# Kernel optimization log

Measured on AMD Instinct MI355X. Metric: run time of the kernel, lower is better.

The kernel has to match this reference:

```python
import jax, jax.numpy as jnp
from jax import lax

D_MODEL = 1024
BATCH = 8
SEQ = 4096
DEPTH = 2

GRID_W = 64
CTX_LEN = 256
N_MIXERS = 2
N_RWKV = (DEPTH + 1) // 2
N_ATTN = DEPTH // 2
RWKV_HEAD = 64
RWKV_HEADS = D_MODEL // RWKV_HEAD
DECAY_LORA = 64
AAA_LORA = 64
GATE_LORA = 128
GN_EPS = 64e-5
ATTN_HEAD = 64
ATTN_HEADS = D_MODEL // ATTN_HEAD
KV_HEADS = 4
KV_GROUP = ATTN_HEADS // KV_HEADS
Q_BLOCK = 128
ROPE_THETA = 10000.0
D_FF = 4 * D_MODEL
NORM_EPS = 1e-6


def rms_norm(x, gain, eps=NORM_EPS):
    xf = x.astype(jnp.float32)
    y = xf * lax.rsqrt(jnp.mean(xf * xf, -1, keepdims=True) + eps)
    return (y * gain.astype(jnp.float32)).astype(x.dtype)


def modulate(h, shift, scale):
    return h * (1 + scale) + shift


def sqrelu_mlp(h, w1, w2):
    return jnp.square(jax.nn.relu(h @ w1)) @ w2


def grid_shift(x, rows):
    b, s, d = x.shape
    q = d // 4
    g = x.reshape(b, rows, GRID_W, d)
    left = jnp.pad(g[:, :, :-1, :q], ((0, 0), (0, 0), (1, 0), (0, 0)))
    right = jnp.pad(g[:, :, 1:, q:2 * q], ((0, 0), (0, 0), (0, 1), (0, 0)))
    up = jnp.pad(g[:, :-1, :, 2 * q:3 * q], ((0, 0), (1, 0), (0, 0), (0, 0)))
    down = jnp.pad(g[:, 1:, :, 3 * q:], ((0, 0), (0, 1), (0, 0), (0, 0)))
    return jnp.concatenate([left, right, up, down], -1).reshape(b, s, d)


def seq_shift(x):
    h = x.shape[-1] // 2
    prev = jnp.pad(x[:, :-1, :h], ((0, 0), (1, 0), (0, 0)))
    nxt = jnp.pad(x[:, 1:, h:], ((0, 0), (0, 1), (0, 0)))
    return jnp.concatenate([prev, nxt], -1)


def _wkv_step(state, inp):
    r, w, k, v, kk, bvec = inp
    sa = jnp.einsum('bhvk,bhk->bhv', state, -kk)
    state = state * w[:, :, None, :] + sa[..., None] * bvec[:, :, None, :] + v[..., None] * k[:, :, None, :]
    y = jnp.einsum('bhvk,bhk->bhv', state, r)
    return state, y


def wkv_scan(r, w, k, v, kk, bvec, state0, reverse):
    seqs = tuple(jnp.swapaxes(t, 0, 1) for t in (r, w, k, v, kk, bvec))
    state, y = lax.scan(_wkv_step, state0, seqs, reverse=reverse)
    return state, jnp.swapaxes(y, 0, 1)


def _rwkv_project(h, hs, mu, wr, wk, wv, w0, w1, w2, a0, a1, a2, g1, g2, k_k, k_a):
    b, t, d = h.shape
    hf = h.astype(jnp.float32)
    xx = hs.astype(jnp.float32) - hf
    xr, xw, xk, xv, xa, xg = [hf + xx * mu[j] for j in range(6)]
    split = lambda z: z.reshape(b, t, RWKV_HEADS, RWKV_HEAD)
    r = xr @ wr
    k = xk @ wk
    v = xv @ wv
    g = jax.nn.sigmoid(xg @ g1) @ g2
    kk = split(k * k_k)
    kk = kk * lax.rsqrt(jnp.sum(kk * kk, -1, keepdims=True) + 1e-12)
    dirs = []
    for dr in range(2):
        w_log = -jax.nn.softplus(-(w0[dr] + jnp.tanh(xw @ w1[dr]) @ w2[dr])) - 0.5
        decay = jnp.exp(-jnp.exp(w_log))
        a = jax.nn.sigmoid(a0[dr] + (xa @ a1[dr]) @ a2[dr])
        k_dir = k * (1 + (a - 1) * k_a)
        dirs.append((split(decay), split(k_dir), split(a)))
    return split(r), split(v), g, kk, dirs


def _rwkv_scans(p, init_f, init_b):
    r, v, g, kk, dirs = p
    (dec_f, k_f, a_f), (dec_b, k_b, a_b) = dirs
    s_f, y_f = wkv_scan(r, dec_f, k_f, v, kk, kk * a_f, init_f, False)
    s_b, y_b = wkv_scan(r, dec_b, k_b, v, kk, kk * a_b, init_b, True)
    return s_f, s_b, y_f + y_b


def _rwkv_readout(y, p, r_k, ln_w, ln_b, wo, out_dtype):
    r, v, g, kk, dirs = p
    b, t = y.shape[:2]
    mean = jnp.mean(y, -1, keepdims=True)
    var = jnp.mean(jnp.square(y - mean), -1, keepdims=True)
    yn = ((y - mean) * lax.rsqrt(var + GN_EPS)).reshape(b, t, D_MODEL) * ln_w + ln_b
    bonus = (jnp.sum(r * dirs[0][1] * r_k, -1, keepdims=True)
             + jnp.sum(r * dirs[1][1] * r_k, -1, keepdims=True)) * v
    out = (yn + bonus.reshape(b, t, D_MODEL)) * g
    return (out @ wo).astype(out_dtype)


def rwkv_mix(h_lat, h_ctx, rows, need_ctx, mu, wr, wk, wv, wo, w0, w1, w2, a0, a1, a2, g1, g2, k_k, k_a, r_k, ln_w, ln_b):
    pw = (mu, wr, wk, wv, w0, w1, w2, a0, a1, a2, g1, g2, k_k, k_a)
    zero = jnp.zeros((h_lat.shape[0], RWKV_HEADS, RWKV_HEAD, RWKV_HEAD), jnp.float32)
    p_ctx = _rwkv_project(h_ctx, seq_shift(h_ctx), *pw)
    s_f, s_b, y_ctx = _rwkv_scans(p_ctx, zero, zero)
    p_lat = _rwkv_project(h_lat, grid_shift(h_lat, rows), *pw)
    _, _, y_lat = _rwkv_scans(p_lat, s_f, s_b)
    o_lat = _rwkv_readout(y_lat, p_lat, r_k, ln_w, ln_b, wo, h_lat.dtype)
    o_ctx = _rwkv_readout(y_ctx, p_ctx, r_k, ln_w, ln_b, wo, h_ctx.dtype) if need_ctx else None
    return o_lat, o_ctx


def rope_2d_tables(n_tokens):
    t = jnp.arange(n_tokens)
    row = (t // GRID_W).astype(jnp.float32)
    col = (t % GRID_W).astype(jnp.float32)
    half = ATTN_HEAD // 2
    freqs = ROPE_THETA ** (-jnp.arange(0, half, 2, dtype=jnp.float32) / half)
    ang = jnp.stack([row[:, None] * freqs, col[:, None] * freqs], 0)
    return jnp.cos(ang), jnp.sin(ang)


def apply_rope_2d(x, cos, sin):
    half = ATTN_HEAD // 2
    quarter = half // 2
    outs = []
    for ax in range(2):
        xa = x[..., ax * half:(ax + 1) * half]
        x1, x2 = xa[..., :quarter], xa[..., quarter:]
        c = cos[ax][None, :, None, :]
        s = sin[ax][None, :, None, :]
        outs += [x1 * c - x2 * s, x2 * c + x1 * s]
    return jnp.concatenate(outs, -1)


def attn_mix(h_lat, h_ctx, cos, sin, need_ctx, wqkv, q_norm, k_norm, wo):
    nq = ATTN_HEADS * ATTN_HEAD
    nk = KV_HEADS * ATTN_HEAD
    scale = ATTN_HEAD ** -0.5

    def project(h):
        b, t, _ = h.shape
        qkv = h @ wqkv
        q = qkv[..., :nq].reshape(b, t, ATTN_HEADS, ATTN_HEAD)
        k = qkv[..., nq:nq + nk].reshape(b, t, KV_HEADS, ATTN_HEAD)
        v = qkv[..., nq + nk:].reshape(b, t, KV_HEADS, ATTN_HEAD)
        q = rms_norm(q, q_norm).astype(jnp.float32)
        k = rms_norm(k, k_norm).astype(jnp.float32)
        return q, k, v.astype(jnp.float32)

    ql, kl, vl = project(h_lat)
    ql = apply_rope_2d(ql, cos, sin)
    kl = apply_rope_2d(kl, cos, sin)
    qc, kc, vc = project(h_ctx)
    k_all = jnp.concatenate([kl, kc], 1)
    v_all = jnp.concatenate([vl, vc], 1)
    b, s = ql.shape[:2]
    nb = s // Q_BLOCK
    qb = ql.reshape(b, nb, Q_BLOCK, KV_HEADS, KV_GROUP, ATTN_HEAD).transpose(1, 0, 2, 3, 4, 5)

    def block(q):
        sc = jnp.einsum('bqkgd,bskd->bkgqs', q, k_all) * scale
        p = jax.nn.softmax(sc, -1)
        return jnp.einsum('bkgqs,bskd->bqkgd', p, v_all)

    o = lax.map(block, qb)
    o_lat = (o.transpose(1, 0, 2, 3, 4, 5).reshape(b, s, nq) @ wo).astype(h_lat.dtype)
    o_ctx = None
    if need_ctx:
        c_len = qc.shape[1]
        qg = qc.reshape(b, c_len, KV_HEADS, KV_GROUP, ATTN_HEAD)
        p = jax.nn.softmax(jnp.einsum('bqkgd,bskd->bkgqs', qg, kc) * scale, -1)
        oc = jnp.einsum('bkgqs,bskd->bqkgd', p, vc).reshape(b, c_len, nq)
        o_ctx = (oc @ wo).astype(h_ctx.dtype)
    return o_lat, o_ctx


def setup_inputs(seed: int = 0) -> dict:
    key = jax.random.key(seed)
    ks = iter(jax.random.split(key, 48))
    D = D_MODEL
    nrm = lambda shape, std: jax.random.normal(next(ks), shape, jnp.float32) * std
    uni = lambda shape, lo, hi: jax.random.uniform(next(ks), shape, jnp.float32, lo, hi)
    qkv_w = (ATTN_HEADS + 2 * KV_HEADS) * ATTN_HEAD
    return {
        "x": nrm((BATCH, SEQ, D), 1.0),
        "c": nrm((BATCH, D), 1.0),
        "ctx": nrm((BATCH, CTX_LEN, D), 1.0),
        "c_ctx": nrm((D,), 1.0),
        "w_mod": nrm((DEPTH, D, 6 * D), 0.5 * D ** -0.5),
        "b_mod": nrm((DEPTH, 6 * D), 0.01),
        "norm_mix": 1.0 + nrm((DEPTH, D), 0.05),
        "norm_mlp": 1.0 + nrm((DEPTH, D), 0.05),
        "mlp_w1": nrm((DEPTH, D, D_FF), D ** -0.5),
        "mlp_w2": nrm((DEPTH, D_FF, D), D_FF ** -0.5),
        "rwkv_mu": uni((N_RWKV, 6, D), 0.0, 1.0),
        "rwkv_wr": nrm((N_RWKV, D, D), D ** -0.5),
        "rwkv_wk": nrm((N_RWKV, D, D), D ** -0.5),
        "rwkv_wv": nrm((N_RWKV, D, D), D ** -0.5),
        "rwkv_wo": nrm((N_RWKV, D, D), D ** -0.5),
        "rwkv_w0": uni((N_RWKV, 2, D), -4.0, 1.0),
        "rwkv_w1": nrm((N_RWKV, 2, D, DECAY_LORA), D ** -0.5),
        "rwkv_w2": nrm((N_RWKV, 2, DECAY_LORA, D), 0.5 * DECAY_LORA ** -0.5),
        "rwkv_a0": nrm((N_RWKV, 2, D), 0.1),
        "rwkv_a1": nrm((N_RWKV, 2, D, AAA_LORA), D ** -0.5),
        "rwkv_a2": nrm((N_RWKV, 2, AAA_LORA, D), 0.5 * AAA_LORA ** -0.5),
        "rwkv_g1": nrm((N_RWKV, D, GATE_LORA), D ** -0.5),
        "rwkv_g2": nrm((N_RWKV, GATE_LORA, D), GATE_LORA ** -0.5),
        "rwkv_k_k": 0.85 + nrm((N_RWKV, D), 0.05),
        "rwkv_k_a": 1.0 + nrm((N_RWKV, D), 0.05),
        "rwkv_r_k": nrm((N_RWKV, RWKV_HEADS, RWKV_HEAD), 0.1),
        "rwkv_ln_w": 1.0 + nrm((N_RWKV, D), 0.05),
        "rwkv_ln_b": nrm((N_RWKV, D), 0.01),
        "attn_wqkv": nrm((N_ATTN, D, qkv_w), D ** -0.5),
        "attn_q_norm": 1.0 + nrm((N_ATTN, ATTN_HEAD), 0.05),
        "attn_k_norm": 1.0 + nrm((N_ATTN, ATTN_HEAD), 0.05),
        "attn_wo": nrm((N_ATTN, ATTN_HEADS * ATTN_HEAD, D), (ATTN_HEADS * ATTN_HEAD) ** -0.5),
        "final_norm": 1.0 + nrm((D,), 0.05),
    }


def reference(x, c, ctx, c_ctx, w_mod, b_mod, norm_mix, norm_mlp, mlp_w1, mlp_w2,
              rwkv_mu, rwkv_wr, rwkv_wk, rwkv_wv, rwkv_wo, rwkv_w0, rwkv_w1, rwkv_w2,
              rwkv_a0, rwkv_a1, rwkv_a2, rwkv_g1, rwkv_g2, rwkv_k_k, rwkv_k_a, rwkv_r_k,
              rwkv_ln_w, rwkv_ln_b, attn_wqkv, attn_q_norm, attn_k_norm, attn_wo, final_norm):
    s = x.shape[1]
    rows = s // GRID_W
    cos, sin = rope_2d_tables(s)
    sc = jax.nn.silu(c)
    scc = jax.nn.silu(c_ctx)
    xl, xc = x, ctx
    for i in range(DEPTH):
        j = i // N_MIXERS
        need_ctx = i < DEPTH - 1
        m_l = jnp.split(sc @ w_mod[i] + b_mod[i], 6, -1)
        m_c = jnp.split(scc @ w_mod[i] + b_mod[i], 6, -1)
        h_l = modulate(rms_norm(xl, norm_mix[i]), m_l[0][:, None], m_l[1][:, None])
        h_c = modulate(rms_norm(xc, norm_mix[i]), m_c[0], m_c[1])
        if i % N_MIXERS == 0:
            o_l, o_c = rwkv_mix(h_l, h_c, rows, need_ctx, rwkv_mu[j], rwkv_wr[j], rwkv_wk[j], rwkv_wv[j], rwkv_wo[j],
                                rwkv_w0[j], rwkv_w1[j], rwkv_w2[j], rwkv_a0[j], rwkv_a1[j], rwkv_a2[j],
                                rwkv_g1[j], rwkv_g2[j], rwkv_k_k[j], rwkv_k_a[j], rwkv_r_k[j],
                                rwkv_ln_w[j], rwkv_ln_b[j])
# ... rest of the reference not shown
```

## Files before the change

### kernel.hip

```cpp
#include <hip/hip_runtime.h>
#include <hip/hip_cooperative_groups.h>
#include <cstdint>
#include <cstring>
#include <cstdio>
namespace cg = cooperative_groups;

typedef unsigned short bf16_t;
typedef short bf16x8 __attribute__((ext_vector_type(8)));
typedef float f32x2 __attribute__((ext_vector_type(2)));
typedef float f32x4 __attribute__((ext_vector_type(4)));
typedef float f32x16 __attribute__((ext_vector_type(16)));
typedef __bf16 bf16x2_t __attribute__((ext_vector_type(2)));
#define DI __device__ __forceinline__

constexpr int D = 1024, NB = 8, SEQ = 4096, CTXL = 256;
constexpr int NL = NB * SEQ, NC = NB * CTXL, NT = NL + NC, DFF = 4096;
constexpr int NKEY = SEQ + CTXL;
constexpr int NTHREADS = 512;
constexpr int ROWB = 144;
constexpr int GEMM_STAGE = (256 + 128) * ROWB;
constexpr int LDS_BYTES = 131072 + 16;

struct TJob { const float* src; bf16_t* dst; int K, N, tstart, tiles_n; };

// ... 74 lines not shown
        xr[i] = *(const uint4*)(X + (size_t)tg * ldx + k0 + kc * 8);
        if (LERP) {
          int nb; bool valid;
          if (tok0 < NL) {
            const int s = tg & 4095, col = s & 63, rw = s >> 6, qd = k0 >> 8;
            if (qd == 0) { valid = col > 0; nb = tg - 1; }
            else if (qd == 1) { valid = col < 63; nb = tg + 1; }
            else if (qd == 2) { valid = rw > 0; nb = tg - 64; }
            else { valid = rw < 63; nb = tg + 64; }
          } else {
            const int s = (tg - NL) & 255;
            if (k0 < 512) { valid = s > 0; nb = tg - 1; }
            else { valid = s < 255; nb = tg + 1; }
          }
          if (valid) xn[i] = *(const uint4*)(X + (size_t)nb * ldx + k0 + kc * 8);
          else xn[i] = make_uint4(0, 0, 0, 0);
        }
      }
#pragma unroll
      for (int i = 0; i < 2; ++i) wr[i] = *(const uint4*)(W + (size_t)(f0 + 64 * i + (lrow & 32) + perm32(lrow & 31)) * ldw + k0 + kc * 8);
      if (LERP) { m0 = *(const float4*)(mu + k0 + kc * 8); m1 = *(const float4*)(mu + k0 + kc * 8 + 4); }
    }
    if (kt >= 0) {
      const char* xs = lds + (kt & 1) * GEMM_STAGE;
      const char* wsm = xs + 256 * ROWB;
#pragma unroll
      for (int ks = 0; ks < 2; ++ks) {
        bf16x8 wfr[4], xfr[4];
#pragma unroll
        for (int i = 0; i < 4; ++i) wfr[i] = *(const bf16x8*)(wsm + (wf * 64 + i * 16 + lr) * ROWB + ks * 64 + lq * 16);
#pragma unroll
        for (int i = 0; i < 4; ++i) xfr[i] = *(const bf16x8*)(xs + (wt * 64 + i * 16 + lr) * ROWB + ks * 64 + lq * 16);
#pragma unroll
        for (int fi = 0; fi < 4; ++fi)
#pragma unroll
          for (int ti = 0; ti < 4; ++ti) acc[fi][ti] = MFMA16(wfr[fi], xfr[ti], acc[fi][ti]);
      }
    }
    if (more) {
      char* xs = lds + ((kt + 1) & 1) * GEMM_STAGE;
      char* wsm = xs + 256 * ROWB;
#pragma unroll
      for (int i = 0; i < 4; ++i) {
        uint4 v = xr[i];
        if (LERP) {
          v.x = lerp2(xr[i].x, xn[i].x, m0.x, m0.y);
          v.y = lerp2(xr[i].y, xn[i].y, m0.z, m0.w);
          v.z = lerp2(xr[i].z, xn[i].z, m1.x, m1.y);
          v.w = lerp2(xr[i].w, xn[i].w, m1.z, m1.w);
        }
        *(uint4*)(xs + (lrow + 64 * i) * ROWB + kc * 16) = v;
      }
#pragma unroll
      for (int i = 0; i < 2; ++i) *(uint4*)(wsm + (lrow + 64 * i) * ROWB + kc * 16) = wr[i];
    }
    __syncthreads();
  }
}


namespace g256 {
constexpr int BK = 64, HALF = 128, HT = HALF * BK;
DI int lds_byte(int r, int c) { const int st = (r >> 4) * 2 + (c >> 5), rr = r & 15, cc = c & 31, ob = rr * 64 + cc * 2; return st * 1024 + (ob ^ (((ob >> 9) & 1) << 5)); }
DI void stage_rc(int b, int& R, int& C) { const int st = b / 1024, sb = b % 1024, swz = sb ^ (((sb >> 9) & 1) << 5); R = (st >> 1) * 16 + swz / 64; C = (st & 1) * 32 + (swz % 64) / 2; }
}
#define G_SA(b, h) (((b) * 2 + (h)) * 16384)
#define G_SB(b, h) ((4 + (b) * 2 + (h)) * 16384)
#define G_STAGEV(bufoff, gbase, vo) do { _Pragma("unroll") for (int _i = 0; _i < 2; ++_i) \
    __builtin_amdgcn_global_load_lds((const unsigned*)((const char*)(gbase) + (vo)[_i]), (__attribute__((address_space(3))) unsigned*)(lds + (bufoff) + ldsw + _i * 8192), 16, 0, 0); } while (0)
#define G_LDA(dst, b, h) do { _Pragma("unroll") for (int m = 0; m < 4; ++m) _Pragma("unroll") for (int k = 0; k < 2; ++k) \
    dst[m][k] = *(const __attribute__((address_space(3))) bf16x8*)(lds + G_SA(b, h) + aoff + m * 2048 + k * 1024); } while (0)
#define G_LDB(dst, b, h) do { _Pragma("unroll") for (int n = 0; n < 2; ++n) _Pragma("unroll") for (int k = 0; k < 2; ++k) \
    dst[n][k] = *(const __attribute__((address_space(3))) bf16x8*)(lds + G_SB(b, h) + boff + n * 2048 + k * 1024); } while (0)
#define G_MMA(ai, bj, At, Bt) do { __builtin_amdgcn_s_setprio(1); \
    _Pragma("unroll") for (int m = 0; m < 4; ++m) _Pragma("unroll") for (int n = 0; n < 2; ++n) _Pragma("unroll") for (int k = 0; k < 2; ++k) \
      acc[ai][bj][m][n] = __builtin_amdgcn_mfma_f32_16x16x32_bf16(At[m][k], Bt[n][k], acc[ai][bj][m][n], 0, 0, 0); \
    __builtin_amdgcn_s_setprio(0); } while (0)
#define G_WAIT_V(n) asm volatile("s_waitcnt vmcnt(" #n ")" ::: "memory")
#define G_WAIT_L(n) asm volatile("s_waitcnt lgkmcnt(" #n ")" ::: "memory")
#define G_BAR __builtin_amdgcn_s_barrier()
#define G_SCHED __builtin_amdgcn_sched_barrier(0)

template <bool PERM>
DI void gemm256_tile(const bf16_t* __restrict__ A, const bf16_t* __restrict__ Bt, int K, int brow, int bcol, char* lds_, f32x4 (&acc)[2][2][4][2]) {
  __attribute__((address_space(3))) unsigned char* lds = (__attribute__((address_space(3))) unsigned char*)lds_;
  int tid = threadIdx.x; asm volatile("" : "+v"(tid));
  const int wid = __builtin_amdgcn_readfirstlane(tid >> 6), lane = tid & 63, wr = wid >> 2, wc = wid & 3, fr = lane & 15, fq = lane >> 4;
#pragma unroll
  for (int a = 0; a < 2; ++a)
#pragma unroll
    for (int b = 0; b < 2; ++b)
#pragma unroll
      for (int m = 0; m < 4; ++m)
#pragma unroll
        for (int n = 0; n < 2; ++n) acc[a][b][m][n] = f32x4{0.f, 0.f, 0.f, 0.f};
  unsigned voff[2], voffA[2];
#pragma unroll
  for (int i = 0; i < 2; ++i) { int R, C; g256::stage_rc(tid * 16 + i * 8192, R, C); voff[i] = (unsigned)(R * K + C) * 2u;
    const int Ra = PERM ? ((R & ~31) + perm32(R & 31)) : R; voffA[i] = (unsigned)(Ra * K + C) * 2u; }
  const size_t kstep = 128, hstep = (size_t)128 * K * 2;
  const unsigned ldsw = (unsigned)wid * 1024u;
  const int aoff = g256::lds_byte(wr * 64 + fr, fq * 8), boff = g256::lds_byte(wc * 32 + fr, fq * 8);
  const char* cA = (const char*)A + (size_t)brow * K * 2;
  const char* cB = (const char*)Bt + (size_t)bcol * K * 2;
  bf16x8 At[4][2], B0[2][2], B1[2][2];
  const int nt = K / g256::BK;
  __syncthreads();
  G_STAGEV(G_SB(0, 0), cB, voff); G_STAGEV(G_SA(0, 0), cA, voffA); G_STAGEV(G_SB(0, 1), cB + hstep, voff); G_STAGEV(G_SA(0, 1), cA + hstep, voffA);
  if (wr == 1) G_BAR;
  G_WAIT_V(4); G_BAR;
  G_STAGEV(G_SB(1, 0), cB + kstep, voff); G_STAGEV(G_SA(1, 0), cA + kstep, voffA); G_STAGEV(G_SB(1, 1), cB + hstep + kstep, voff);
  G_WAIT_V(6); G_BAR;
  for (int t = 0; t < nt - 2; t += 2) {
    const char* a1 = cA + (size_t)(t + 1) * kstep;
    const char* a2 = cA + (size_t)(t + 2) * kstep; const char* b2 = cB + (size_t)(t + 2) * kstep;
    const char* a3 = a2 + kstep; const char* b3 = b2 + kstep;
    G_LDB(B0, 0, 0); G_SCHED; G_LDA(At, 0, 0); G_STAGEV(G_SA(1, 1), a1 + hstep, voffA);
    G_WAIT_L(8); G_BAR; G_WAIT_L(0); G_MMA(0, 0, At, B0); G_BAR; G_SCHED;
    G_LDB(B1, 0, 1); G_STAGEV(G_SB(0, 0), b2, voff);
    G_BAR; G_WAIT_L(0); G_MMA(0, 1, At, B1); G_BAR;
    G_LDA(At, 0, 1); G_STAGEV(G_SA(0, 0), a2, voffA);
    G_BAR; G_WAIT_L(0); G_MMA(1, 0, At, B0); G_BAR; G_SCHED;
    G_STAGEV(G_SB(0, 1), b2 + hstep, voff);
    G_WAIT_V(6); G_BAR; G_MMA(1, 1, At, B1); G_BAR;
    G_LDB(B0, 1, 0); G_SCHED; G_LDA(At, 1, 0); G_STAGEV(G_SA(0, 1), a2 + hstep, voffA);
    G_WAIT_L(8); G_BAR; G_WAIT_L(0); G_MMA(0, 0, At, B0); G_BAR; G_SCHED;
    G_LDB(B1, 1, 1); G_STAGEV(G_SB(1, 0), b3, voff);
    G_BAR; G_WAIT_L(0); G_MMA(0, 1, At, B1); G_BAR;
    G_LDA(At, 1, 1); G_STAGEV(G_SA(1, 0), a3, voffA);
    G_BAR; G_WAIT_L(0); G_MMA(1, 0, At, B0); G_BAR; G_SCHED;
    G_STAGEV(G_SB(1, 1), b3 + hstep, voff);
    G_WAIT_V(6); G_BAR; G_MMA(1, 1, At, B1); G_BAR;
  }
  { G_LDB(B0, 0, 0); G_LDA(At, 0, 0); G_STAGEV(G_SA(1, 1), cA + (size_t)(nt - 1) * kstep + hstep, voffA);
    G_BAR; G_WAIT_L(0); G_MMA(0, 0, At, B0); G_BAR;
    G_LDB(B1, 0, 1); G_BAR; G_WAIT_L(0); G_MMA(0, 1, At, B1); G_BAR;
    G_LDA(At, 0, 1); G_WAIT_V(4); G_BAR; G_WAIT_L(0); G_MMA(1, 0, At, B0); G_MMA(1, 1, At, B1); G_BAR; }
  { G_LDB(B0, 1, 0); G_LDA(At, 1, 0); G_WAIT_V(2); G_BAR; G_WAIT_L(0); G_MMA(0, 0, At, B0); G_BAR;
    G_LDB(B1, 1, 1); G_WAIT_V(0); G_BAR; G_WAIT_L(0); G_MMA(0, 1, At, B1); G_BAR;
    G_LDA(At, 1, 1); G_BAR; G_WAIT_L(0); G_MMA(1, 0, At, B0); G_MMA(1, 1, At, B1); G_BAR; }
  if (wr == 0) G_BAR;
}

DI void tile_map(int L, int total, int ntm, int ntn, int& mt, int& nt) {
  const int q = total >> 3, r = total & 7, xcd = L & 7, off = L >> 3;
  const int id = (xcd < r ? xcd * (q + 1) : r * (q + 1) + (xcd - r) * q) + off;
  const int nig = 8 * ntn, g = id / nig, w = id % nig, fm = g * 8, gsz = min(ntm - fm, 8);
  mt = fm + w % gsz; nt = w / gsz;
}
DI void convert_tile(const TJob& jb, int t, char* lds) {
  float* tile = (float*)lds;
  const int tid = threadIdx.x;
  const int tk = t / jb.tiles_n, tn = t % jb.tiles_n;
  const int k0 = tk * 64, n0 = tn * 64;
  __syncthreads();
#pragma unroll
  for (int i = 0; i < 2; ++i) {
    const int idx = tid + 512 * i, row = idx >> 4, c4 = idx & 15;
    const float4 v = *(const float4*)(jb.src + (size_t)(k0 + row) * jb.N + n0 + c4 * 4);
    tile[row * 65 + c4 * 4 + 0] = v.x; tile[row * 65 + c4 * 4 + 1] = v.y; tile[row * 65 + c4 * 4 + 2] = v.z; tile[row * 65 + c4 * 4 + 3] = v.w;
  }
  __syncthreads();
  const int n = tid >> 3, kc = tid & 7;
  float v[8];
#pragma unroll
  for (int j = 0; j < 8; ++j) v[j] = tile[(kc * 8 + j) * 65 + n];
  uint4 o;
  o.x = pack2(v[0], v[1]); o.y = pack2(v[2], v[3]); o.z = pack2(v[4], v[5]); o.w = pack2(v[6], v[7]);
  *(uint4*)(jb.dst + (size_t)(n0 + n) * jb.K + k0 + kc * 8) = o;
}

DI void mod_unit(const Params& p, int mu_, char* lds) {
  const int tid = threadIdx.x;
  const int layer = mu_ / 96, cc = mu_ % 96;
  float* sc = (float*)lds;
  float* red = sc + 9 * 1024;
  __syncthreads();
  for (int i = tid; i < 9 * 1024; i += 512) {
    const int row = i >> 10, k = i & 1023;
    const float v = row < 8 ? p.c[row * 1024 + k] : p.c_ctx[k];
    sc[i] = v / (1.f + __expf(-v));
  }
  __syncthreads();
  const int kg = tid >> 6, col = tid & 63;
  const float* w = p.w_mod + (size_t)layer * 1024 * 6144 + cc * 64 + col;
  float a[9];
#pragma unroll
// ... 548 lines not shown
    const int tok0 = mt * 256, f0 = nt * 128;
    f32x4 g[4][4];
    gemm_tile<false>(p.L1, 384, p.g2T, 128, 128, tok0, f0, lds, g, nullptr);
    const int head = nt * 2 + wf;
#pragma unroll
    for (int ti = 0; ti < 4; ++ti) {
      const int t = tok0 + wt * 64 + ti * 16 + lr;
      float y[2][8];
      float sum = 0.f;
#pragma unroll
      for (int pp = 0; pp < 2; ++pp) {
        const int f = f0 + wf * 64 + pp * 32 + lq * 8;
        float ya[8], yb[8];
        unpack_bf8(*(const uint4*)(p.S[3] + HM(t, f)), ya);
        unpack_bf8(*(const uint4*)(p.S[4] + HM(t, f)), yb);
#pragma unroll
        for (int e2 = 0; e2 < 8; ++e2) { y[pp][e2] = ya[e2] + yb[e2]; sum += y[pp][e2]; }
      }
      sum += __shfl_xor(sum, 16); sum += __shfl_xor(sum, 32);
      const float mean = sum * (1.f / 64.f);
      float vs = 0.f;
#pragma unroll
      for (int pp = 0; pp < 2; ++pp)
#pragma unroll
        for (int e2 = 0; e2 < 8; ++e2) { const float d = y[pp][e2] - mean; vs += d * d; }
      vs += __shfl_xor(vs, 16); vs += __shfl_xor(vs, 32);
      const float rstd = rsqrtf(vs * (1.f / 64.f) + 64e-5f);
      const float bon = p.BON[(size_t)head * NT + t];
#pragma unroll
      for (int pp = 0; pp < 2; ++pp) {
        const int f = f0 + wf * 64 + pp * 32 + lq * 8;
        const float4 lwl = *(const float4*)(p.ln_w + f), lwh = *(const float4*)(p.ln_w + f + 4);
        const float4 lbl = *(const float4*)(p.ln_b + f), lbh = *(const float4*)(p.ln_b + f + 4);
        const float lw8[8] = {lwl.x, lwl.y, lwl.z, lwl.w, lwh.x, lwh.y, lwh.z, lwh.w};
        const float lb8[8] = {lbl.x, lbl.y, lbl.z, lbl.w, lbh.x, lbh.y, lbh.z, lbh.w};
        float v8[8];
        unpack_bf8(*(const uint4*)(p.S[1] + HM(t, f)), v8);
        f32x4 oa, ob;
#pragma unroll
        for (int j = 0; j < 4; ++j) {
          oa[j] = ((y[pp][j] - mean) * rstd * lw8[j] + lb8[j] + bon * v8[j]) * g[2 * pp][ti][j];
          ob[j] = ((y[pp][4 + j] - mean) * rstd * lw8[4 + j] + lb8[4 + j] + bon * v8[4 + j]) * g[2 * pp + 1][ti][j];
        }
        store_bf8(p.S[0] + (size_t)t * 1024 + f, oa, ob);
      }
    }
  }
}

DI void phase_gemm_resid(const Params& p, char* lds, const bf16_t* A, const bf16_t* W, int K, int ntm,
                                 const float* xin_l, const float* xin_c, const float* gate) {
  const int lane = threadIdx.x & 63, wave = threadIdx.x >> 6;
  const int wr = wave >> 2, wc = wave & 3;
  const int total = ntm * 4;
  for (int u = blockIdx.x; u < total; u += gridDim.x) {
    int mt, nt; tile_map(u, total, ntm, 4, mt, nt);
    f32x4 acc[2][2][4][2];
    gemm256_tile<true>(W, A, K, nt * 256, mt * 256, lds, acc);
    int lane_o = threadIdx.x & 63; asm volatile("" : "+v"(lane_o));
    const int fr = lane_o & 15, fq = lane_o >> 4;
#pragma unroll
    for (int bj = 0; bj < 2; ++bj)
#pragma unroll
      for (int n = 0; n < 2; ++n) {
        const int t = mt * 256 + bj * 128 + wc * 32 + n * 16 + fr;
        const int bp = t < NL ? (t >> 12) : 8;
        const float* xi = t < NL ? xin_l + (size_t)t * 1024 : xin_c + (size_t)(t - NL) * 1024;
        float* xo = t < NL ? p.out + (size_t)t * 1024 : p.XC + (size_t)(t - NL) * 1024;
#pragma unroll
        for (int ai = 0; ai < 2; ++ai)
#pragma unroll
          for (int mp = 0; mp < 2; ++mp) {
            const int f = nt * 256 + ai * 128 + wr * 64 + mp * 32 + fq * 8;
            const float4 g0 = *(const float4*)(gate + bp * 6144 + f), g1 = *(const float4*)(gate + bp * 6144 + f + 4);
            const float4 x0 = *(const float4*)(xi + f), x1 = *(const float4*)(xi + f + 4);
            const f32x4 a = acc[ai][bj][2 * mp][n], b = acc[ai][bj][2 * mp + 1][n];
            *(float4*)(xo + f) = make_float4(x0.x + g0.x * a[0], x0.y + g0.y * a[1], x0.z + g0.z * a[2], x0.w + g0.w * a[3]);
            *(float4*)(xo + f + 4) = make_float4(x1.x + g1.x * b[0], x1.y + g1.y * b[1], x1.z + g1.z * b[2], x1.w + g1.w * b[3]);
          }
      }
  }
}

DI void phase_up(const Params& p, char* lds, const bf16_t* H, const bf16_t* W, bf16_t* U, int ntm) {
  const int lane = threadIdx.x & 63, wave = threadIdx.x >> 6;
  const int wr = wave >> 2, wc = wave & 3;
  const int total = ntm * 16;
  for (int u = blockIdx.x; u < total; u += gridDim.x) {
    int mt, nt; tile_map(u, total, ntm, 16, mt, nt);
    f32x4 acc[2][2][4][2];
    gemm256_tile<true>(W, H, 1024, nt * 256, mt * 256, lds, acc);
    int lane_o = threadIdx.x & 63; asm volatile("" : "+v"(lane_o));
    const int fr = lane_o & 15, fq = lane_o >> 4;
#pragma unroll
    for (int bj = 0; bj < 2; ++bj)
#pragma unroll
      for (int n = 0; n < 2; ++n) {
        const int t = mt * 256 + bj * 128 + wc * 32 + n * 16 + fr;
#pragma unroll
        for (int ai = 0; ai < 2; ++ai)
#pragma unroll
          for (int mp = 0; mp < 2; ++mp) {
            const int f = nt * 256 + ai * 128 + wr * 64 + mp * 32 + fq * 8;
            f32x4 a = acc[ai][bj][2 * mp][n], b = acc[ai][bj][2 * mp + 1][n];
#pragma unroll
            for (int j = 0; j < 4; ++j) { const float ra = fmaxf(a[j], 0.f), rb = fmaxf(b[j], 0.f); a[j] = ra * ra; b[j] = rb * rb; }
            store_bf8(U + (size_t)t * 4096 + f, a, b);
          }
      }
  }
}

DI void phase_qkv(const Params& p, char* lds) {
  const int lane = threadIdx.x & 63, wave = threadIdx.x >> 6;
  const int wr = wave >> 2, wc = wave & 3;
  const int total = (NT / 256) * 6;
  bf16_t* Q = p.S[0]; bf16_t* KA = p.S[1]; bf16_t* VT = p.S[2];
  for (int u = blockIdx.x; u < total; u += gridDim.x) {
    int mt, nt; tile_map(u, total, NT / 256, 6, mt, nt);
    if (mt >= NL / 256 && nt < 4) continue;
    f32x4 acc[2][2][4][2];
    gemm256_tile<false>(p.wqkvT, p.S[5], 1024, nt * 256, mt * 256, lds, acc);
    int lane_o = threadIdx.x & 63; asm volatile("" : "+v"(lane_o));
    const int fr = lane_o & 15, fq = lane_o >> 4;
#pragma unroll
    for (int bj = 0; bj < 2; ++bj)
#pragma unroll
      for (int n = 0; n < 2; ++n) {
        const int t = mt * 256 + bj * 128 + wc * 32 + n * 16 + fr;
        const bool lat = t < NL;
        const int b = lat ? (t >> 12) : ((t - NL) >> 8);
        const int key = lat ? (t & 4095) : 4096 + ((t - NL) & 255);
#pragma unroll
        for (int ai = 0; ai < 2; ++ai) {
          const int hh = ai * 2 + wr;
          asm volatile("" ::: "memory");
          if (nt < 5) {
            float ss = 0.f;
#pragma unroll
            for (int m = 0; m < 4; ++m)
#pragma unroll
              for (int j = 0; j < 4; ++j) ss += acc[ai][bj][m][n][j] * acc[ai][bj][m][n][j];
            ss += __shfl_xor(ss, 16); ss += __shfl_xor(ss, 32);
            const float rstd = rsqrtf(ss * (1.f / 64.f) + 1e-6f);
            const float* gn = nt < 4 ? p.q_norm : p.k_norm;
            float v[4][4];
#pragma unroll
            for (int m = 0; m < 4; ++m) {
              const float4 g4 = *(const float4*)(gn + m * 16 + fq * 4);
              v[m][0] = acc[ai][bj][m][n][0] * rstd * g4.x; v[m][1] = acc[ai][bj][m][n][1] * rstd * g4.y;
              v[m][2] = acc[ai][bj][m][n][2] * rstd * g4.z; v[m][3] = acc[ai][bj][m][n][3] * rstd * g4.w;
            }
            if (lat) {
              const int s = t & 4095, rowp = s >> 6, colp = s & 63;
#pragma unroll
              for (int j = 0; j < 4; ++j) {
                const float2 cs0 = *(const float2*)(p.TAB + (rowp * 16 + fq * 4 + j) * 2);
                const float2 cs1 = *(const float2*)(p.TAB + (colp * 16 + fq * 4 + j) * 2);
                const float x1 = v[0][j], x2 = v[1][j], z1 = v[2][j], z2 = v[3][j];
                v[0][j] = x1 * cs0.x - x2 * cs0.y; v[1][j] = x2 * cs0.x + x1 * cs0.y;
                v[2][j] = z1 * cs1.x - z2 * cs1.y; v[3][j] = z2 * cs1.x + z1 * cs1.y;
              }
            }
            if (nt < 4) {
              const float qs = 0.125f * 1.4426950408889634f;
              const int head = nt * 4 + hh;
// ... 134 lines not shown
#define XB_XCNT(j)  (256  + 64 * (j))
#define XB_XSUB(j)  (1280 + 64 * (j))
#define XB_XGEN(j)  (2304 + 64 * (j))
#define XB_TOP      3328
#define XB_TOPGEN   3392
#define XCD_BAR_WORDS 3456
#define XB_SPIN_CAP (1u << 18)
#define LAS __attribute__((address_space(3)))

__device__ __forceinline__ unsigned xb_ld(unsigned* p)              { return __hip_atomic_load(p, __ATOMIC_RELAXED, __HIP_MEMORY_SCOPE_AGENT); }
__device__ __forceinline__ unsigned xb_add(unsigned* p, unsigned v) { return __hip_atomic_fetch_add(p, v, __ATOMIC_RELAXED, __HIP_MEMORY_SCOPE_AGENT); }
__device__ __forceinline__ unsigned xb_xcc_id() { return (unsigned)__builtin_amdgcn_s_getreg((3 << 11) | 20) & 0xFu; }
#define XB_SPIN(cond, bar) do { unsigned _sp = 0; while (cond) { __builtin_amdgcn_s_sleep(1); \
    if ((++_sp & 255u) == 0u) { if (xb_ld(&(bar)[XB_TMO])) break; if (_sp > XB_SPIN_CAP) { atomicAdd(&(bar)[XB_TMO], 1u); break; } } } } while (0)

struct XcdBarrier {
    unsigned* bar; unsigned x;
    volatile LAS unsigned* st;
};

__device__ __forceinline__ XcdBarrier xcd_barrier_post(unsigned* bar, volatile LAS unsigned* st) {
    XcdBarrier b; b.bar = bar; b.x = xb_xcc_id(); b.st = st;
    if (threadIdx.x == 0) (void)xb_add(&bar[XB_XCNT(b.x)], 1u);
    return b;
}
__device__ __forceinline__ void xcd_barrier_complete(unsigned* bar, unsigned x, unsigned& nloc, unsigned& nx) {
    const unsigned G = gridDim.x * gridDim.y * gridDim.z;
    unsigned sum, cnt, mine, sp = 0u;
    for (;;) {
        sum = 0u; cnt = 0u; mine = 0u;
#pragma unroll
        for (unsigned j = 0; j < 16; ++j) { const unsigned c = xb_ld(&bar[XB_XCNT(j)]); sum += c; cnt += (c > 0u) ? 1u : 0u; mine = (j == x) ? c : mine; }
        if (sum == G) break;
        __builtin_amdgcn_s_sleep(1);
        if ((++sp & 255u) == 0u) { if (xb_ld(&bar[XB_TMO])) break; if (sp > XB_SPIN_CAP) { atomicAdd(&bar[XB_TMO], 1u); break; } }
    }
    nloc = mine > 0u ? mine : 1u; nx = cnt > 0u ? cnt : 1u;
}

__device__ __forceinline__ void xcd_barrier(const XcdBarrier& b) {
    asm volatile("s_waitcnt vmcnt(0)" ::: "memory");
    __syncthreads();
    if (threadIdx.x == 0) {
        unsigned* bar = b.bar;
        __builtin_amdgcn_s_waitcnt(0);
        unsigned nloc = b.st[0], nx = b.st[1];
        if (nloc == 0u) { xcd_barrier_complete(bar, b.x, nloc, nx); b.st[0] = nloc; b.st[1] = nx; }
        const unsigned old = xb_add(&bar[XB_XSUB(b.x)], 1u);
        const unsigned gen = old / nloc;
        if (old + 1u == (gen + 1u) * nloc) {
            __builtin_amdgcn_fence(__ATOMIC_RELEASE, "agent");
            asm volatile("s_waitcnt vmcnt(0)" ::: "memory");
            const unsigned og = xb_add(&bar[XB_TOP], 1u);
            const unsigned tg = og / nx;
            if (og + 1u == (tg + 1u) * nx) xb_add(&bar[XB_TOPGEN], 1u);
            else XB_SPIN(xb_ld(&bar[XB_TOPGEN]) == tg, bar);
            __builtin_amdgcn_fence(__ATOMIC_ACQUIRE, "agent");
            xb_add(&bar[XB_XGEN(b.x)], 1u);
            asm volatile("s_waitcnt vmcnt(0)" ::: "memory");
        } else {
            XB_SPIN(xb_ld(&bar[XB_XGEN(b.x)]) == gen, bar);
            __builtin_amdgcn_fence(__ATOMIC_ACQUIRE, "agent");
            asm volatile("s_waitcnt vmcnt(0)" ::: "memory");
        }
    }
    __syncthreads();
}


DI void run_phase(const Params& p, int ph, char* lds) {
  const float* mod0 = p.MOD;
  const float* mod1 = p.MOD + 9 * 6144;
  switch (ph) {
    case 0: phase0(p, lds); break;
    case 1: norm_mod_phase(p.x, p.ctx, p.norm_mix, mod0, 0, 1, p.Hd, NT); break;
    case 2: phase_proj(p, lds); break;
    case 20: phase_mix(p); break;
    case 3: phase_prep(p, lds); break;
    case 4: phase_scan(p, lds); break;
    case 5: phase_readout(p, lds); break;
    case 6: phase_gemm_resid(p, lds, p.S[0], p.woT, 1024, NT / 256, p.x, p.ctx, mod0 + 2 * 1024); break;
    case 7: norm_mod_phase(p.out, p.XC, p.norm_mlp, mod0, 3, 4, p.S[5], NT); break;
    case 8: phase_up(p, lds, p.S[5], p.w1T[0], p.S[0], NT / 256); break;
    case 9: phase_gemm_resid(p, lds, p.S[0], p.w2T[0], 4096, NT / 256, p.out, p.XC, mod0 + 5 * 1024); break;
    case 10: norm_mod_phase(p.out, p.XC, p.norm_mix + 1024, mod1, 0, 1, p.S[5], NT); break;
    case 11: phase_qkv(p, lds); break;
    case 12: phase_attn(p, lds); break;
    case 13: phase_gemm_resid(p, lds, p.S[3], p.awoT, 1024, NL / 256, p.out, p.XC, mod1 + 2 * 1024); break;
    case 14: norm_mod_phase(p.out, p.XC, p.norm_mlp + 1024, mod1, 3, 4, p.S[5], NL); break;
    case 15: phase_up(p, lds, p.S[5], p.w1T[1], p.S[0], NL / 256); break;
    case 16: phase_gemm_resid(p, lds, p.S[0], p.w2T[1], 4096, NL / 256, p.out, p.XC, mod1 + 5 * 1024); break;
    case 17: final_norm_phase(p); break;
  }
}
constexpr int NPHASE = 18;

__global__ void __launch_bounds__(NTHREADS) mega_kernel(Params p) {
  extern __shared__ __attribute__((aligned(16))) char lds[];
  cg::grid_group grid = cg::this_grid();
  volatile LAS unsigned* st = (volatile LAS unsigned*)(LAS char*)(lds + 131072);
  if (threadIdx.x == 0) { st[0] = 0u; st[1] = 0u; }
  if (blockIdx.x == 0) for (int i = threadIdx.x; i < XCD_BAR_WORDS; i += NTHREADS) p.BAR[i] = 0u;
  __syncthreads();
  run_phase(p, 0, lds);
  grid.sync();
  const XcdBarrier xb = xcd_barrier_post(p.BAR, st);
#define PH(n) run_phase(p, n, lds); xcd_barrier(xb);
  PH(1) PH(20) PH(2) PH(3) PH(4) PH(5) PH(6) PH(7) PH(8) PH(9) PH(10) PH(11) PH(12) PH(13) PH(14) PH(15) PH(16)
  run_phase(p, 17, lds);
}

extern "C" void kernel_launch(void* const* d_in, const int* in_sizes, int n_in, void* d_out, int out_size, void* d_ws, size_t ws_size, hipStream_t stream) {
  Params p;
  memset(&p, 0, sizeof(p));
  const float* const* in = (const float* const*)d_in;
  p.x = in[0]; p.c = in[1]; p.ctx = in[2]; p.c_ctx = in[3]; p.w_mod = in[4]; p.b_mod = in[5]; p.norm_mix = in[6]; p.norm_mlp = in[7];
  p.mlp_w1 = in[8]; p.mlp_w2 = in[9]; p.mu = in[10]; p.wr = in[11]; p.wk = in[12]; p.wv = in[13]; p.wo = in[14]; p.w0 = in[15]; p.w1 = in[16];
  p.w2 = in[17]; p.a0 = in[18]; p.a1 = in[19]; p.a2 = in[20]; p.g1 = in[21]; p.g2 = in[22]; p.k_k = in[23]; p.k_a = in[24]; p.r_k = in[25];
  p.ln_w = in[26]; p.ln_b = in[27]; p.wqkv = in[28]; p.q_norm = in[29]; p.k_norm = in[30]; p.awo = in[31]; p.final_norm = in[32];
  p.out = (float*)d_out;
  char* ws = (char*)d_ws;
  size_t off = 0;
  auto take = [&](size_t bytes) -> char* { char* r = ws + off; off += (bytes + 255) & ~(size_t)255; return r; };
  p.Wcat = (bf16_t*)take((size_t)3456 * 1024 * 2);
  p.L2w = (bf16_t*)take((size_t)4 * 65536 * 2);
  p.g2T = (bf16_t*)take((size_t)1024 * 128 * 2);
  p.woT = (bf16_t*)take((size_t)1024 * 1024 * 2);
  p.w1T[0] = (bf16_t*)take((size_t)4096 * 1024 * 2);
  p.w1T[1] = (bf16_t*)take((size_t)4096 * 1024 * 2);
  p.w2T[0] = (bf16_t*)take((size_t)4096 * 1024 * 2);
  p.w2T[1] = (bf16_t*)take((size_t)4096 * 1024 * 2);
  p.wqkvT = (bf16_t*)take((size_t)1536 * 1024 * 2);
  p.awoT = (bf16_t*)take((size_t)1024 * 1024 * 2);
  p.MOD = (float*)take((size_t)2 * 9 * 6144 * 4);
  p.TAB = (float*)take((size_t)1024 * 2 * 4);
  p.XC = (float*)take((size_t)NC * 1024 * 4);
  p.BAR = (unsigned*)take((size_t)XCD_BAR_WORDS * 4);
  for (int i = 0; i < 6; ++i) p.S[i] = (bf16_t*)take((size_t)NT * 1024 * 2);
  if (off > ws_size) { fprintf(stderr, "kernel_launch: workspace too small (%zu needed, %zu given)\n", off, ws_size); return; }
  char* ob = (char*)d_out;
  p.Hd = (bf16_t*)ob;
  p.L1 = (bf16_t*)(ob + (size_t)NT * 1024 * 2);
  p.BON = (float*)(ob + (size_t)NT * 1024 * 2 + (size_t)NT * 384 * 2);
  p.NRM = (float*)(ob + (size_t)NT * 1024 * 2 + (size_t)NT * 384 * 2 + (size_t)NT * 16 * 4);
  int nj = 0, tiles = 0;
  auto job = [&](const float* src, bf16_t* dst, int K, int N) {
    p.jobs[nj].src = src; p.jobs[nj].dst = dst; p.jobs[nj].K = K; p.jobs[nj].N = N; p.jobs[nj].tstart = tiles; p.jobs[nj].tiles_n = N / 64;
    tiles += (K / 64) * (N / 64); ++nj;
  };
  job(p.wr, p.Wcat, 1024, 1024);
  job(p.wk, p.Wcat + (size_t)1024 * 1024, 1024, 1024);
  job(p.wv, p.Wcat + (size_t)2048 * 1024, 1024, 1024);
  job(p.g1, p.Wcat + (size_t)3072 * 1024, 1024, 128);
  job(p.w1, p.Wcat + (size_t)3200 * 1024, 1024, 64);
  job(p.w1 + 65536, p.Wcat + (size_t)3264 * 1024, 1024, 64);
  job(p.a1, p.Wcat + (size_t)3328 * 1024, 1024, 64);
  job(p.a1 + 65536, p.Wcat + (size_t)3392 * 1024, 1024, 64);
  job(p.a2, p.L2w, 64, 1024);
  job(p.a2 + 65536, p.L2w + 65536, 64, 1024);
  job(p.w2, p.L2w + 2 * 65536, 64, 1024);
  job(p.w2 + 65536, p.L2w + 3 * 65536, 64, 1024);
  job(p.g2, p.g2T, 128, 1024);
  job(p.wo, p.woT, 1024, 1024);
  job(p.mlp_w1, p.w1T[0], 1024, 4096);
  job(p.mlp_w1 + (size_t)4096 * 1024, p.w1T[1], 1024, 4096);
  job(p.mlp_w2, p.w2T[0], 4096, 1024);
  job(p.mlp_w2 + (size_t)4096 * 1024, p.w2T[1], 4096, 1024);
  job(p.wqkv, p.wqkvT, 1024, 1536);
  job(p.awo, p.awoT, 1024, 1024);
  p.njobs = nj; p.total_tiles = tiles;

  static int grid_blocks = 0;
  if (!grid_blocks) {
    (void)hipFuncSetAttribute((const void*)mega_kernel, hipFuncAttributeMaxDynamicSharedMemorySize, LDS_BYTES);
    int dev = 0, cus = 0, per_cu = 0;
    (void)hipGetDevice(&dev);
    (void)hipDeviceGetAttribute(&cus, hipDeviceAttributeMultiprocessorCount, dev);
    if (hipOccupancyMaxActiveBlocksPerMultiprocessor(&per_cu, (const void*)mega_kernel, NTHREADS, LDS_BYTES) != hipSuccess || per_cu < 1) per_cu = 1;
    if (cus <= 0) cus = 256;
    grid_blocks = cus * per_cu;
    (void)hipGetLastError();
  }
  void* args[] = {&p};
  hipError_t e = hipLaunchCooperativeKernel((const void*)mega_kernel, dim3(grid_blocks), dim3(NTHREADS), args, LDS_BYTES, stream);
  if (e != hipSuccess) fprintf(stderr, "cooperative launch failed: %s (grid %d)\n", hipGetErrorString(e), grid_blocks);
}
```

Baseline: 3.502 ms.

## Split-K the tail tiles of layer-0 down-projection GEMM to balance waves

Layer 0's down-projection GEMM has 544 output tiles. The first 512 are computed normally with a fused gated residual. The remaining 32 tail tiles are split along K into 8 slices; their partial sums go to a workspace and a new reduce phase, placed after an extra grid barrier, adds them into the residual. This targets the tail wave where only a few blocks stay busy, and pays for it with an extra barrier, partial-sum traffic and a leading-dimension parameter on the GEMM tile.

```diff
diff --git a/kernel.hip b/kernel.hip
--- a/kernel.hip
+++ b/kernel.hip
@@ -180,7 +180,8 @@
 #define G_SCHED __builtin_amdgcn_sched_barrier(0)
 
 template <bool PERM>
-DI void gemm256_tile(const bf16_t* __restrict__ A, const bf16_t* __restrict__ Bt, int K, int brow, int bcol, char* lds_, f32x4 (&acc)[2][2][4][2]) {
+DI void gemm256_tile(const bf16_t* __restrict__ A, const bf16_t* __restrict__ Bt, int K, int brow, int bcol, char* lds_, f32x4 (&acc)[2][2][4][2], int ld = 0) {
+  if (ld == 0) ld = K;
   __attribute__((address_space(3))) unsigned char* lds = (__attribute__((address_space(3))) unsigned char*)lds_;
   int tid = threadIdx.x; asm volatile("" : "+v"(tid));
   const int wid = __builtin_amdgcn_readfirstlane(tid >> 6), lane = tid & 63, wr = wid >> 2, wc = wid & 3, fr = lane & 15, fq = lane >> 4;
@@ -194,13 +195,13 @@
         for (int n = 0; n < 2; ++n) acc[a][b][m][n] = f32x4{0.f, 0.f, 0.f, 0.f};
   unsigned voff[2], voffA[2];
 #pragma unroll
-  for (int i = 0; i < 2; ++i) { int R, C; g256::stage_rc(tid * 16 + i * 8192, R, C); voff[i] = (unsigned)(R * K + C) * 2u;
-    const int Ra = PERM ? ((R & ~31) + perm32(R & 31)) : R; voffA[i] = (unsigned)(Ra * K + C) * 2u; }
-  const size_t kstep = 128, hstep = (size_t)128 * K * 2;
+  for (int i = 0; i < 2; ++i) { int R, C; g256::stage_rc(tid * 16 + i * 8192, R, C); voff[i] = (unsigned)(R * ld + C) * 2u;
+    const int Ra = PERM ? ((R & ~31) + perm32(R & 31)) : R; voffA[i] = (unsigned)(Ra * ld + C) * 2u; }
+  const size_t kstep = 128, hstep = (size_t)128 * ld * 2;
   const unsigned ldsw = (unsigned)wid * 1024u;
   const int aoff = g256::lds_byte(wr * 64 + fr, fq * 8), boff = g256::lds_byte(wc * 32 + fr, fq * 8);
-  const char* cA = (const char*)A + (size_t)brow * K * 2;
-  const char* cB = (const char*)Bt + (size_t)bcol * K * 2;
+  const char* cA = (const char*)A + (size_t)brow * ld * 2;
+  const char* cB = (const char*)Bt + (size_t)bcol * ld * 2;
   bf16x8 At[4][2], B0[2][2], B1[2][2];
   const int nt = K / g256::BK;
   __syncthreads();
@@ -915,6 +916,79 @@
   }
 }
 
+constexpr int DT_MAIN = 512, DT_TOTAL = 544, DT_SLICES = 8;
+DI void phase_down_split(const Params& p, char* lds, const float* gate) {
+  const int wave = threadIdx.x >> 6;
+  const int wr = wave >> 2, wc = wave & 3;
+  const bf16_t* A = p.S[0]; const bf16_t* W = p.w2T[0];
+  for (int u = blockIdx.x; u < DT_MAIN; u += gridDim.x) {
+    int mt, nt; tile_map(u, DT_TOTAL, NT / 256, 4, mt, nt);
+    f32x4 acc[2][2][4][2];
+    gemm256_tile<true>(W, A, 4096, nt * 256, mt * 256, lds, acc);
+    int lane_o = threadIdx.x & 63; asm volatile("" : "+v"(lane_o));
+    const int fr = lane_o & 15, fq = lane_o >> 4;
+#pragma unroll
+    for (int bj = 0; bj < 2; ++bj)
+#pragma unroll
+      for (int n = 0; n < 2; ++n) {
+        const int t = mt * 256 + bj * 128 + wc * 32 + n * 16 + fr;
+        const int bp = t < NL ? (t >> 12) : 8;
+        float* xo = t < NL ? p.out + (size_t)t * 1024 : p.XC + (size_t)(t - NL) * 1024;
+#pragma unroll
+        for (int ai = 0; ai < 2; ++ai)
+#pragma unroll
+          for (int mp = 0; mp < 2; ++mp) {
+            const int f = nt * 256 + ai * 128 + wr * 64 + mp * 32 + fq * 8;
+            const float4 g0 = *(const float4*)(gate + bp * 6144 + f), g1 = *(const float4*)(gate + bp * 6144 + f + 4);
+            const float4 x0 = *(const float4*)(xo + f), x1 = *(const float4*)(xo + f + 4);
+            const f32x4 a = acc[ai][bj][2 * mp][n], b = acc[ai][bj][2 * mp + 1][n];
+            *(float4*)(xo + f) = make_float4(x0.x + g0.x * a[0], x0.y + g0.y * a[1], x0.z + g0.z * a[2], x0.w + g0.w * a[3]);
+            *(float4*)(xo + f + 4) = make_float4(x1.x + g1.x * b[0], x1.y + g1.y * b[1], x1.z + g1.z * b[2], x1.w + g1.w * b[3]);
+          }
+      }
+  }
+  f32x4* part = (f32x4*)p.S[4];
+  for (int w = blockIdx.x; w < (DT_TOTAL - DT_MAIN) * DT_SLICES; w += gridDim.x) {
+    const int tile = w >> 3, sl = w & 7;
+    int mt, nt; tile_map(DT_MAIN + tile, DT_TOTAL, NT / 256, 4, mt, nt);
+    f32x4 acc[2][2][4][2];
+    gemm256_tile<true>(W + sl * 512, A + sl * 512, 512, nt * 256, mt * 256, lds, acc, 4096);
+    int tid_o = threadIdx.x; asm volatile("" : "+v"(tid_o));
+    f32x4* dst = part + (size_t)(tile * DT_SLICES + sl) * 32 * 512 + tid_o;
+#pragma unroll
+    for (int ai = 0; ai < 2; ++ai)
+#pragma unroll
+      for (int bj = 0; bj < 2; ++bj)
+#pragma unroll
+        for (int m = 0; m < 4; ++m)
+#pragma unroll
+          for (int n = 0; n < 2; ++n) dst[(((ai * 2 + bj) * 4 + m) * 2 + n) * 512] = acc[ai][bj][m][n];
+  }
+}
+DI void phase_down_reduce(const Params& p, const float* gate) {
+  const int tid = threadIdx.x, lane = tid & 63, wave = tid >> 6;
+  const int wr = wave >> 2, wc = wave & 3, fr = lane & 15, fq = lane >> 4;
+  const f32x4* part = (const f32x4*)p.S[4];
+  for (int w = blockIdx.x; w < (DT_TOTAL - DT_MAIN) * 8; w += gridDim.x) {
+    const int tile = w >> 3, pt = w & 7;
+    int mt, nt; tile_map(DT_MAIN + tile, DT_TOTAL, NT / 256, 4, mt, nt);
+#pragma unroll
+    for (int i = 0; i < 4; ++i) {
+      const int k = pt * 4 + i, ai = k >> 4, bj = (k >> 3) & 1, m = (k >> 1) & 3, n = k & 1;
+      f32x4 s = part[((size_t)(tile * DT_SLICES + 0) * 32 + k) * 512 + tid];
+#pragma unroll
+      for (int sl = 1; sl < DT_SLICES; ++sl) s += part[((size_t)(tile * DT_SLICES + sl) * 32 + k) * 512 + tid];
+      const int t = mt * 256 + bj * 128 + wc * 32 + n * 16 + fr;
+      const int bp = t < NL ? (t >> 12) : 8;
+      float* xo = t < NL ? p.out + (size_t)t * 1024 : p.XC + (size_t)(t - NL) * 1024;
+      const int f = nt * 256 + ai * 128 + wr * 64 + (m >> 1) * 32 + fq * 8 + (m & 1) * 4;
+      const float4 g0 = *(const float4*)(gate + bp * 6144 + f);
+      const float4 x0 = *(const float4*)(xo + f);
+      *(float4*)(xo + f) = make_float4(x0.x + g0.x * s[0], x0.y + g0.y * s[1], x0.z + g0.z * s[2], x0.w + g0.w * s[3]);
+    }
+  }
+}
+
 DI void phase_up(const Params& p, char* lds, const bf16_t* H, const bf16_t* W, bf16_t* U, int ntm) {
   const int lane = threadIdx.x & 63, wave = threadIdx.x >> 6;
   const int wr = wave >> 2, wc = wave & 3;
@@ -1215,7 +1289,8 @@
     case 6: phase_gemm_resid(p, lds, p.S[0], p.woT, 1024, NT / 256, p.x, p.ctx, mod0 + 2 * 1024); break;
     case 7: norm_mod_phase(p.out, p.XC, p.norm_mlp, mod0, 3, 4, p.S[5], NT); break;
     case 8: phase_up(p, lds, p.S[5], p.w1T[0], p.S[0], NT / 256); break;
-    case 9: phase_gemm_resid(p, lds, p.S[0], p.w2T[0], 4096, NT / 256, p.out, p.XC, mod0 + 5 * 1024); break;
+    case 9: phase_down_split(p, lds, mod0 + 5 * 1024); break;
+    case 21: phase_down_reduce(p, mod0 + 5 * 1024); break;
     case 10: norm_mod_phase(p.out, p.XC, p.norm_mix + 1024, mod1, 0, 1, p.S[5], NT); break;
     case 11: phase_qkv(p, lds); break;
     case 12: phase_attn(p, lds); break;
@@ -1239,7 +1314,7 @@
   grid.sync();
   const XcdBarrier xb = xcd_barrier_post(p.BAR, st);
 #define PH(n) run_phase(p, n, lds); xcd_barrier(xb);
-  PH(1) PH(20) PH(2) PH(3) PH(4) PH(5) PH(6) PH(7) PH(8) PH(9) PH(10) PH(11) PH(12) PH(13) PH(14) PH(15) PH(16)
+  PH(1) PH(20) PH(2) PH(3) PH(4) PH(5) PH(6) PH(7) PH(8) PH(9) PH(21) PH(10) PH(11) PH(12) PH(13) PH(14) PH(15) PH(16)
   run_phase(p, 17, lds);
 }
 
```

Measured after the change: 3.480 ms. No clear change (-0.6%).
